# Optimization experiments

Hardware: AMD Instinct MI355X
Metric: run time of the kernel (lower is better)

Reference implementation:

```python
"""Hybrid bidirectional encoder trunk: DEPTH layers of parallel head groups.

Each layer: adaLN(c) shift/scale/gate -> pre-RMSNorm -> ONE combined input projection whose
columns are partitioned among three token-mixer head groups (multi-head latent attention,
2-D neighbourhood attention, differential attention) plus a SiLU gate path per group ->
per-group mixing -> gated branch outputs concatenated -> ONE output projection -> gated residual.

Inputs:  x (BATCH, SEQ, D_MODEL) f32, c (BATCH, D_MODEL) f32, per-layer weights stacked on a
leading DEPTH axis.  Output: (BATCH, SEQ, D_MODEL).
"""
import math
import jax, jax.numpy as jnp
from jax import lax

D_MODEL = 1024
BATCH = 8
SEQ = 4096
DEPTH = 2

GRID_W = 64
EPS = 1e-6
ROPE_THETA = 10000.0
Q_BLOCK = 128

MLA_HEADS = 6
MLA_NOPE = 64
MLA_ROPE = 32
MLA_V = 64
MLA_QK = MLA_NOPE + MLA_ROPE
Q_LORA = 256
KV_LORA = 128
MLA_WIDTH = MLA_HEADS * MLA_V

NA_HEADS = 6
NA_DIM = 64
NA_WIDTH = NA_HEADS * NA_DIM
NA_KR_MAX = 8
NA_KC = 16

DIFF_HEADS = 4
DIFF_QK = 32
DIFF_V = 2 * DIFF_QK
DIFF_WIDTH = DIFF_HEADS * DIFF_V

MIX_WIDTH = MLA_WIDTH + NA_WIDTH + DIFF_WIDTH

IN_SIZES = (Q_LORA, KV_LORA, MLA_ROPE, 3 * NA_WIDTH, 3 * DIFF_WIDTH, MLA_WIDTH, NA_WIDTH, DIFF_WIDTH)
N_IN = sum(IN_SIZES)
IN_SPLITS = tuple(sum(IN_SIZES[:i + 1]) for i in range(len(IN_SIZES) - 1))


def rms_norm(x, g):
    xf = x.astype(jnp.float32)
    y = xf * lax.rsqrt(jnp.mean(xf * xf, axis=-1, keepdims=True) + EPS)
    return (y * g.astype(jnp.float32)).astype(x.dtype)


def rope_tables(seq_len, dim):
    inv = ROPE_THETA ** (-jnp.arange(0, dim, 2, dtype=jnp.float32) / dim)
    ang = jnp.arange(seq_len, dtype=jnp.float32)[:, None] * inv[None, :]
    return jnp.cos(ang), jnp.sin(ang)


def apply_rope(x, cos, sin):
    half = x.shape[-1] // 2
    shape = (1, x.shape[1]) + (1,) * (x.ndim - 3) + (half,)
    cs, sn = cos.reshape(shape), sin.reshape(shape)
    xf = x.astype(jnp.float32)
    x1, x2 = xf[..., :half], xf[..., half:]
    return jnp.concatenate([x1 * cs - x2 * sn, x2 * cs + x1 * sn], axis=-1).astype(x.dtype)


def blocked_attention(q, k, v, scale):
    B, S, H, d = q.shape
    dv = v.shape[-1]
    nb = S // Q_BLOCK
    qb = q.reshape(B, nb, Q_BLOCK, H, d).transpose(1, 0, 2, 3, 4)

    def one(qi):
        s = jnp.einsum('bqhd,bkhd->bhqk', qi, k, preferred_element_type=jnp.float32) * scale
        p = jax.nn.softmax(s, axis=-1)
        return jnp.einsum('bhqk,bkhe->bqhe', p.astype(v.dtype), v)

    out = lax.map(one, qb)
    return out.transpose(1, 0, 2, 3, 4).reshape(B, S, H, dv)


def blocked_diff_attention(q, k, v, lam, scale):
    B, S, H, _, d = q.shape
    dv = v.shape[-1]
    nb = S // Q_BLOCK
    qb = q.reshape(B, nb, Q_BLOCK, H, 2, d).transpose(1, 0, 2, 3, 4, 5)

    def one(qi):
        s = jnp.einsum('bqhnd,bkhnd->bhnqk', qi, k, preferred_element_type=jnp.float32) * scale
        p = jax.nn.softmax(s, axis=-1)
        a = p[:, :, 0] - lam * p[:, :, 1]
        return jnp.einsum('bhqk,bkhe->bqhe', a.astype(v.dtype), v)

    out = lax.map(one, qb)
    return out.transpose(1, 0, 2, 3, 4).reshape(B, S, H, dv)


def neighborhood_attention(q, k, v, rpb, scale):
    B, S, H, d = q.shape
    rows = S // GRID_W
    kr = min(NA_KR_MAX, rows)
    kc = NA_KC
    qg = q.reshape(B, rows, GRID_W, H, d)
    kg = k.reshape(B, rows, GRID_W, H, d)
    vg = v.reshape(B, rows, GRID_W, H, d)
    col = jnp.arange(GRID_W)
    col_start = jnp.clip(col - kc // 2, 0, GRID_W - kc)
    col_idx = col_start[:, None] + jnp.arange(kc)[None, :]
    dc = col_idx - col[:, None] + (NA_KC - 1)

    def one(r):
        r0 = jnp.clip(r - kr // 2, 0, rows - kr)
        q_r = lax.dynamic_index_in_dim(qg, r, axis=1, keepdims=False)
        k_r = lax.dynamic_slice_in_dim(kg, r0, kr, axis=1)[:, :, col_idx]
        v_r = lax.dynamic_slice_in_dim(vg, r0, kr, axis=1)[:, :, col_idx]
        dr = r0 + jnp.arange(kr) - r + (NA_KR_MAX - 1)
        bias = rpb[:, dr[:, None, None], dc[None, :, :]]
        s = jnp.einsum('bchd,brcjhd->bhcrj', q_r, k_r, preferred_element_type=jnp.float32) * scale
        s = s + bias.transpose(0, 2, 1, 3)[None].astype(jnp.float32)
        p = jax.nn.softmax(s.reshape(B, H, GRID_W, kr * kc), axis=-1).reshape(B, H, GRID_W, kr, kc)
        return jnp.einsum('bhcrj,brcjhd->bchd', p.astype(v.dtype), v_r)

    out = lax.map(one, jnp.arange(rows))
    return out.transpose(1, 0, 2, 3, 4).reshape(B, S, H, d)


def hybrid_layer(x, c, layer_idx, ada_w, ada_b, norm_g, w_in, q_lat_g, w_uq, kv_lat_g, w_ukv,
                 mla_q_g, mla_k_g, na_q_g, na_k_g, na_rpb, diff_q_g, diff_k_g,
                 lam_q1, lam_k1, lam_q2, lam_k2, subln_g, w_out,
                 cos_mla, sin_mla, cos_diff, sin_diff):
    B, S, _ = x.shape
    mod = jax.nn.silu(c) @ ada_w + ada_b
    shift, scale, gate = jnp.split(mod, 3, axis=-1)
    h = rms_norm(x, norm_g) * (1.0 + scale[:, None, :]) + shift[:, None, :]

    proj = h @ w_in
    c_q, c_kv, k_pe, na_qkv, diff_qkv, g_mla, g_na, g_diff = jnp.split(proj, IN_SPLITS, axis=-1)

    q = (rms_norm(c_q, q_lat_g) @ w_uq).reshape(B, S, MLA_HEADS, MLA_QK)
    kv = (rms_norm(c_kv, kv_lat_g) @ w_ukv).reshape(B, S, MLA_HEADS, MLA_NOPE + MLA_V)
    k_nope, v_mla = kv[..., :MLA_NOPE], kv[..., MLA_NOPE:]
    k = jnp.concatenate([k_nope, jnp.broadcast_to(k_pe[:, :, None, :], (B, S, MLA_HEADS, MLA_ROPE))], axis=-1)
    q = rms_norm(q, mla_q_g)
    k = rms_norm(k, mla_k_g)
    q = jnp.concatenate([q[..., :MLA_NOPE], apply_rope(q[..., MLA_NOPE:], cos_mla, sin_mla)], axis=-1)
    k = jnp.concatenate([k[..., :MLA_NOPE], apply_rope(k[..., MLA_NOPE:], cos_mla, sin_mla)], axis=-1)
    o_mla = blocked_attention(q, k, v_mla, MLA_QK ** -0.5).reshape(B, S, MLA_WIDTH)

    qn, kn, vn = jnp.split(na_qkv, 3, axis=-1)
    qn = rms_norm(qn.reshape(B, S, NA_HEADS, NA_DIM), na_q_g)
    kn = rms_norm(kn.reshape(B, S, NA_HEADS, NA_DIM), na_k_g)
    vn = vn.reshape(B, S, NA_HEADS, NA_DIM)
    o_na = neighborhood_attention(qn, kn, vn, na_rpb, NA_DIM ** -0.5).reshape(B, S, NA_WIDTH)

    qd, kd, vd = jnp.split(diff_qkv, 3, axis=-1)
    qd = apply_rope(rms_norm(qd.reshape(B, S, DIFF_HEADS, 2, DIFF_QK), diff_q_g), cos_diff, sin_diff)
    kd = apply_rope(rms_norm(kd.reshape(B, S, DIFF_HEADS, 2, DIFF_QK), diff_k_g), cos_diff, sin_diff)
    vd = vd.reshape(B, S, DIFF_HEADS, DIFF_V)
    lam_init = 0.8 - 0.6 * math.exp(-0.3 * layer_idx)
    f32 = jnp.float32
    lam = (jnp.exp(jnp.sum(lam_q1.astype(f32) * lam_k1.astype(f32)))
           - jnp.exp(jnp.sum(lam_q2.astype(f32) * lam_k2.astype(f32))) + lam_init)
    o_d = blocked_diff_attention(qd, kd, vd, lam, DIFF_QK ** -0.5)
    o_d = (rms_norm(o_d, subln_g) * (1.0 - lam_init)).reshape(B, S, DIFF_WIDTH)

    y = jnp.concatenate([o_mla * jax.nn.silu(g_mla),
                         o_na * jax.nn.silu(g_na),
                         o_d * jax.nn.silu(g_diff)], axis=-1) @ w_out
    return x + gate[:, None, :] * y


def setup_inputs(seed: int = 0) -> dict:
    key = jax.random.key(seed)
    ks = jax.random.split(key, 24)
    f32 = jnp.float32
    L = DEPTH

    def nrm(k, shape, s):
        return jax.random.normal(k, shape, f32) * s

    def gain(k, shape):
        return 1.0 + 0.05 * jax.random.normal(k, shape, f32)

    return {
        "x": jax.random.normal(ks[0], (BATCH, SEQ, D_MODEL), f32),
        "c": jax.random.normal(ks[1], (BATCH, D_MODEL), f32),
        "ada_w": nrm(ks[2], (L, D_MODEL, 3 * D_MODEL), 0.5 * D_MODEL ** -0.5),
        "ada_b": nrm(ks[3], (L, 3 * D_MODEL), 0.02),
        "norm_g": gain(ks[4], (L, D_MODEL)),
        "w_in": nrm(ks[5], (L, D_MODEL, N_IN), D_MODEL ** -0.5),
        "q_lat_g": gain(ks[6], (L, Q_LORA)),
        "w_uq": nrm(ks[7], (L, Q_LORA, MLA_HEADS * MLA_QK), Q_LORA ** -0.5),
        "kv_lat_g": gain(ks[8], (L, KV_LORA)),
        "w_ukv": nrm(ks[9], (L, KV_LORA, MLA_HEADS * (MLA_NOPE + MLA_V)), KV_LORA ** -0.5),
        "mla_q_g": gain(ks[10], (L, MLA_QK)),
        "mla_k_g": gain(ks[11], (L, MLA_QK)),
        "na_q_g": gain(ks[12], (L, NA_DIM)),
        "na_k_g": gain(ks[13], (L, NA_DIM)),
        "na_rpb": nrm(ks[14], (L, NA_HEADS, 2 * NA_KR_MAX - 1, 2 * NA_KC - 1), 0.1),
        "diff_q_g": gain(ks[15], (L, DIFF_QK)),
        "diff_k_g": gain(ks[16], (L, DIFF_QK)),
        "lam_q1": nrm(ks[17], (L, DIFF_QK), 0.1),
        "lam_k1": nrm(ks[18], (L, DIFF_QK), 0.1),
        "lam_q2": nrm(ks[19], (L, DIFF_QK), 0.1),
        "lam_k2": nrm(ks[20], (L, DIFF_QK), 0.1),
        "subln_g": gain(ks[21], (L, DIFF_V)),
        "w_out": nrm(ks[22], (L, MIX_WIDTH, D_MODEL), MIX_WIDTH ** -0.5),
    }


def reference(x, c, ada_w, ada_b, norm_g, w_in, q_lat_g, w_uq, kv_lat_g, w_ukv,
              mla_q_g, mla_k_g, na_q_g, na_k_g, na_rpb, diff_q_g, diff_k_g,
              lam_q1, lam_k1, lam_q2, lam_k2, subln_g, w_out):
    S = x.shape[1]
    cos_mla, sin_mla = rope_tables(S, MLA_ROPE)
    cos_diff, sin_diff = rope_tables(S, DIFF_QK)
    h = x
    for i in range(DEPTH):
        h = hybrid_layer(h, c, i, ada_w[i], ada_b[i], norm_g[i], w_in[i], q_lat_g[i], w_uq[i],
                         kv_lat_g[i], w_ukv[i], mla_q_g[i], mla_k_g[i], na_q_g[i], na_k_g[i],
                         na_rpb[i], diff_q_g[i], diff_k_g[i], lam_q1[i], lam_k1[i], lam_q2[i],
                         lam_k2[i], subln_g[i], w_out[i], cos_mla, sin_mla, cos_diff, sin_diff)
    return h
```

## Files before the change

kernel.hip:

```cpp
#include <hip/hip_runtime.h>
#include <hip/hip_cooperative_groups.h>
#include <cstdio>
namespace cg = cooperative_groups;

typedef unsigned short u16;
using bf16x8 = __attribute__((ext_vector_type(8))) short;
using f32x16 = __attribute__((ext_vector_type(16))) float;
using u32x4  = __attribute__((ext_vector_type(4))) unsigned;
using u32x2  = __attribute__((ext_vector_type(2))) unsigned;

#define USE_COOP 1
#define REPS 1, 1, 1, 1, 1, 1

constexpr int D = 1024, NB = 8, S = 4096, M = NB * S, NL = 2;
constexpr int NIN = 3360, NINP = 3456, NP = 2336;
constexpr int NPS = 2368;
constexpr float EPS = 1e-6f;
constexpr float LOG2E = 1.4426950408889634f;

constexpr int C_CQ = 0, C_CKV = 256, C_KPE = 384, C_NAQ = 416, C_NAK = 800, C_NAV = 1184, C_DQ = 1568, C_DK = 1824, C_DV = 2080;

constexpr int XCD_BAR_WORDS_C = 3456;
constexpr size_t OFF_WIN  = 0;
constexpr size_t SZ_WIN   = (size_t)NL * NINP * 1024 * 2;
constexpr size_t OFF_WUQ  = OFF_WIN + SZ_WIN;
constexpr size_t SZ_WUQ   = (size_t)NL * 640 * 256 * 2;
constexpr size_t OFF_WUKV = OFF_WUQ + SZ_WUQ;
constexpr size_t SZ_WUKV  = (size_t)NL * 768 * 128 * 2;
constexpr size_t OFF_WOUT = OFF_WUKV + SZ_WUKV;
constexpr size_t SZ_WOUT  = (size_t)NL * 1024 * 1024 * 2;
constexpr size_t OFF_MOD  = OFF_WOUT + SZ_WOUT;
constexpr size_t SZ_MOD   = (size_t)NL * NB * 3072 * 4;
constexpr size_t OFF_LAM  = OFF_MOD + SZ_MOD;
constexpr size_t SZ_LAM   = 256;
constexpr size_t OFF_ROPE = OFF_LAM + SZ_LAM;
constexpr size_t SZ_ROPE  = (size_t)S * 16 * 8;
constexpr size_t OFF_A    = OFF_ROPE + SZ_ROPE;
constexpr size_t SZ_QRAW  = (size_t)M * 576 * 2;
constexpr size_t SZ_KVRAW = (size_t)M * 768 * 2;
constexpr size_t SZ_A     = SZ_QRAW + SZ_KVRAW;
constexpr size_t OFF_PROJ = OFF_A + SZ_A;
constexpr size_t SZ_PROJ  = (size_t)M * NPS * 2;
constexpr size_t OFF_KMLA = OFF_PROJ + SZ_PROJ;
constexpr size_t SZ_KMLA  = (size_t)NB * 6 * S * 96 * 2;
constexpr size_t OFF_VMLA = OFF_KMLA + SZ_KMLA;
constexpr size_t SZ_VMLA  = (size_t)NB * 6 * 64 * S * 2;
constexpr size_t OFF_VNA  = OFF_VMLA + SZ_VMLA;
constexpr size_t SZ_VNA   = SZ_VMLA;
constexpr size_t OFF_VD   = OFF_VNA + SZ_VNA;
constexpr size_t SZ_VD    = (size_t)NB * 4 * 64 * S * 2;
constexpr size_t OFF_MIX  = OFF_VD + SZ_VD;
constexpr size_t SZ_MIX   = (size_t)M * 1024 * 2;
constexpr size_t OFF_BAR  = OFF_MIX + SZ_MIX;
constexpr size_t SZ_BAR   = (size_t)XCD_BAR_WORDS_C * 4;
constexpr size_t WS_TOTAL = OFF_BAR + SZ_BAR;
static_assert(WS_TOTAL <= (size_t)512 * 1024 * 1024, "workspace too large");

constexpr int SMEM_BYTES = 110592;
constexpr int NT = 512;

struct Params {
  const float *x, *c, *ada_w, *ada_b, *norm_g, *w_in, *q_lat_g, *w_uq, *kv_lat_g, *w_ukv, *mla_q_g, *mla_k_g,
      *na_q_g, *na_k_g, *na_rpb, *diff_q_g, *diff_k_g, *lam_q1, *lam_k1, *lam_q2, *lam_k2, *subln_g, *w_out;
  float* out;
  char* ws;
  int phase_lo, phase_hi;
  int reps[6];
};

typedef __bf16 bf16x2_t __attribute__((ext_vector_type(2)));
typedef float f32x2_t __attribute__((ext_vector_type(2)));
__device__ __forceinline__ unsigned cvtpk(float lo, float hi) {
  f32x2_t f = {lo, hi};
  bf16x2_t b = __builtin_convertvector(f, bf16x2_t);
  return __builtin_bit_cast(unsigned, b);
}
__device__ __forceinline__ float bflo(unsigned w) { return __uint_as_float(w << 16); }
__device__ __forceinline__ float bfhi(unsigned w) { return __uint_as_float(w & 0xffff0000u); }
__device__ __forceinline__ float silu_f(float v) { return v / (1.f + __expf(-v)); }
__device__ __forceinline__ f32x16 mfma(bf16x8 a, bf16x8 b, f32x16 c) { return __builtin_amdgcn_mfma_f32_32x32x16_bf16(a, b, c, 0, 0, 0); }
__device__ __forceinline__ int crow(int reg, int h) { return (reg & 3) + 8 * (reg >> 2) + 4 * h; }

__device__ __forceinline__ void transpose_tile(const float* __restrict__ src, int K, int N, const float* __restrict__ gain,
                               u16* __restrict__ dst, int kt, int nt, float* lds) {
  const int tid = threadIdx.x;
  for (int i = tid; i < 4096; i += NT) {
    int kk = i >> 6, nn = i & 63;
    int k = kt * 64 + kk, n = nt * 64 + nn;
    float v = (n < N) ? src[(size_t)k * N + n] : 0.f;
    if (gain) v *= gain[k];
    lds[kk * 65 + nn] = v;
  }
  __syncthreads();
  for (int i = tid; i < 512; i += NT) {
    int nn = i >> 3, kc = i & 7;
    float f[8];
#pragma unroll
    for (int j = 0; j < 8; ++j) f[j] = lds[(kc * 8 + j) * 65 + nn];
    u32x4 w = {cvtpk(f[0], f[1]), cvtpk(f[2], f[3]), cvtpk(f[4], f[5]), cvtpk(f[6], f[7])};
    *(u32x4*)&dst[(size_t)(nt * 64 + nn) * K + kt * 64 + kc * 8] = w;
  }
  __syncthreads();
}

__device__ __forceinline__ void mod_item(const Params& p, int item, char* smem) {
  const int l = item / 48, jt = item % 48;
  const int tid = threadIdx.x, jj = tid & 63, kq = tid >> 6;
  float* sc = (float*)smem;
  float* part = sc + 8192;
  for (int i = tid; i < 8192; i += NT) sc[i] = silu_f(p.c[i]);
  __syncthreads();
  float acc[8];
#pragma unroll
  for (int b = 0; b < 8; ++b) acc[b] = 0.f;
  const float* w = p.ada_w + (size_t)l * 1024 * 3072 + jt * 64 + jj;
#pragma unroll 4
  for (int k = kq * 128; k < kq * 128 + 128; ++k) {
    float wv = w[(size_t)k * 3072];
#pragma unroll
    for (int b = 0; b < 8; ++b) acc[b] += sc[b * 1024 + k] * wv;
  }
#pragma unroll
  for (int b = 0; b < 8; ++b) part[(kq * 8 + b) * 64 + jj] = acc[b];
  __syncthreads();
  float* mod = (float*)(p.ws + OFF_MOD);
  for (int i = tid; i < 512; i += NT) {
    int b = i >> 6, j = i & 63;
    float v = 0.f;
#pragma unroll
    for (int q = 0; q < 8; ++q) v += part[(q * 8 + b) * 64 + j];
    v += p.ada_b[l * 3072 + jt * 64 + j];
    mod[((size_t)l * NB + b) * 3072 + jt * 64 + j] = v;
  }
  __syncthreads();
}

__device__ __forceinline__ void rope_item(const Params& p, int item) {
  const int e = item * NT + threadIdx.x;
  const int s = e >> 4, i = e & 15;
  double inv = 1.0;
  for (int j = 0; j < i; ++j) inv *= 0.5623413251903491;
// ... 107 lines not shown
  const int lrow = tid >> 3, lkc = tid & 7;
  const u16* Ap = A + (size_t)(m0 + lrow) * lda + lkc * 8;
  const u16* Bp = Bt + (size_t)(n0 + lrow) * ldb + lkc * 8;
#define GLOAD(RA, RB, kt) { _Pragma("unroll") for (int i = 0; i < 4; ++i) RA[i] = *(const u32x4*)(Ap + (size_t)(i * 64) * lda + (kt) * 64); \
                            _Pragma("unroll") for (int i = 0; i < 2; ++i) RB[i] = *(const u32x4*)(Bp + (size_t)(i * 64) * ldb + (kt) * 64); }
#define SSTORE(RA, RB, buf) { _Pragma("unroll") for (int i = 0; i < 4; ++i) *(u32x4*)&As[(buf) * STAGE + (lrow + i * 64) * LDT + lkc * 8] = RA[i]; \
                              _Pragma("unroll") for (int i = 0; i < 2; ++i) *(u32x4*)&Bs[(buf) * STAGE + (lrow + i * 64) * LDT + lkc * 8] = RB[i]; }
  auto compute = [&](int buf) {
    const u16* as = As + buf * STAGE + (wm * 64 + r) * LDT + h * 8;
    const u16* bs = Bs + buf * STAGE + (wn * 64 + r) * LDT + h * 8;
#pragma unroll
    for (int ks = 0; ks < 4; ++ks) {
      bf16x8 a0 = *(const bf16x8*)(as + ks * 16);
      bf16x8 a1 = *(const bf16x8*)(as + 32 * LDT + ks * 16);
      bf16x8 b0 = *(const bf16x8*)(bs + ks * 16);
      bf16x8 b1 = *(const bf16x8*)(bs + 32 * LDT + ks * 16);
      acc[0][0] = mfma(a0, b0, acc[0][0]);
      acc[0][1] = mfma(a0, b1, acc[0][1]);
      acc[1][0] = mfma(a1, b0, acc[1][0]);
      acc[1][1] = mfma(a1, b1, acc[1][1]);
    }
  };
  GLOAD(ra0, rb0, 0);
  SSTORE(ra0, rb0, 0);
  GLOAD(ra1, rb1, 1);
  __syncthreads();
#pragma unroll
  for (int kt = 0; kt < nk; kt += 2) {
    if (kt + 2 < nk) GLOAD(ra0, rb0, kt + 2);
    compute(0);
    SSTORE(ra1, rb1, 1);
    __syncthreads();
    if (kt + 3 < nk) GLOAD(ra1, rb1, kt + 3);
    compute(1);
    if (kt + 2 < nk) SSTORE(ra0, rb0, 0);
    __syncthreads();
  }
#undef GLOAD
#undef SSTORE
  if (STAGED) {
    u16* Cw = (u16*)smem + wave * (64 * 72);
    const bool odd = lane & 1;
#pragma unroll
    for (int mb = 0; mb < 2; ++mb)
#pragma unroll
      for (int nb = 0; nb < 2; ++nb) {
        const int cl = nb * 32 + r;
        const int gcol = n0 + wn * 64 + cl;
#pragma unroll
        for (int q = 0; q < 16; q += 2) {
          const float a = tr(gcol, acc[mb][nb][q]), b = tr(gcol, acc[mb][nb][q + 1]);
          const float x = odd ? a : b;
          const float y = __int_as_float(__builtin_amdgcn_update_dpp(0, __float_as_int(x), 0xB1, 0xF, 0xF, true));
          const unsigned pk = odd ? cvtpk(y, b) : cvtpk(a, y);
          const int rl = mb * 32 + crow(q, h) + (odd ? 1 : 0);
          *(unsigned*)&Cw[rl * 72 + (cl & ~1)] = pk;
        }
      }
    __syncthreads();
#pragma unroll
    for (int i = 0; i < 8; ++i) {
      const int id = lane + i * 64;
      const int row = id >> 3, ch = id & 7;
      u32x4 v = *(const u32x4*)&Cw[row * 72 + ch * 8];
      u16* d = dstf(m0 + wm * 64 + row, n0 + wn * 64 + ch * 8);
      if (d) *(u32x4*)d = v;
    }
    __syncthreads();
  } else {
#pragma unroll
    for (int mb = 0; mb < 2; ++mb)
#pragma unroll
      for (int nb = 0; nb < 2; ++nb) {
        const int col = n0 + wn * 64 + nb * 32 + r;
#pragma unroll
        for (int q = 0; q < 16; ++q) {
          const int row = m0 + wm * 64 + mb * 32 + crow(q, h);
          epi(row, col, acc[mb][nb][q]);
        }
      }
  }
}

__shared__ int s_vb;
__device__ __forceinline__ int vblock() { return s_vb; }

__device__ __forceinline__ void phase_gemm1(const Params& p, int l, char* smem) {
  const u16* A = (const u16*)(p.ws + OFF_A);
  const u16* Bt = (const u16*)(p.ws + OFF_WIN) + (size_t)l * NINP * 1024;
  u16* proj = (u16*)(p.ws + OFF_PROJ);
  u16* mix = (u16*)(p.ws + OFF_MIX);
  for (int t = vblock(); t < 128 * 27; t += gridDim.x) {
    const int mt = t / 27, nt = t % 27;
    gemm_tile<true, 16>(A, 1024, Bt, 1024, mt * 256, nt * 128, smem,
      [&](int col, float v) { return (col >= NP) ? silu_f(v) : v; },
      [&](int row, int col8) -> u16* { return (col8 < NP) ? proj + (size_t)row * NPS + col8 : ((col8 < NIN) ? mix + (size_t)row * 1024 + (col8 - NP) : (u16*)nullptr); },
      [&](int, int, float) {});
  }
}

__device__ __forceinline__ void phase_upproj(const Params& p, int l, char* smem) {
  const u16* proj = (const u16*)(p.ws + OFF_PROJ);
  u16* qraw = (u16*)(p.ws + OFF_A);
  u16* kvraw = (u16*)(p.ws + OFF_A + SZ_QRAW);
  const u16* wuq = (const u16*)(p.ws + OFF_WUQ) + (size_t)l * 640 * 256;
  const u16* wukv = (const u16*)(p.ws + OFF_WUKV) + (size_t)l * 768 * 128;
  for (int t = vblock(); t < 128 * 11; t += gridDim.x) {
    const int mt = t / 11, nt = t % 11;
    if (nt < 5) {
      gemm_tile<true, 4>(proj + C_CQ, NPS, wuq, 256, mt * 256, nt * 128, smem,
        [&](int, float v) { return v; },
        [&](int row, int col8) -> u16* { return (col8 < 576) ? qraw + (size_t)row * 576 + col8 : (u16*)nullptr; },
        [&](int, int, float) {});
    } else {
      gemm_tile<true, 2>(proj + C_CKV, NPS, wukv, 128, mt * 256, (nt - 5) * 128, smem,
        [&](int, float v) { return v; },
        [&](int row, int col8) -> u16* { return kvraw + (size_t)row * 768 + col8; },
        [&](int, int, float) {});
    }
  }
}

__device__ __forceinline__ void phase_gemm2(const Params& p, int l, char* smem, bool dry) {
  const u16* A = (const u16*)(p.ws + OFF_MIX);
  const u16* Bt = (const u16*)(p.ws + OFF_WOUT) + (size_t)l * 1024 * 1024;
  const float* xin = (l == 0) ? p.x : p.out;
  const float* gate = (const float*)(p.ws + OFF_MOD) + (size_t)l * NB * 3072 + 2048;
  float* out = p.out;
  for (int t = vblock(); t < 128 * 8; t += gridDim.x) {
    const int mt = t / 8, nt = t % 8;
    const int b = (mt * 256) / S;
    const float* gb = gate + (size_t)b * 3072;
    gemm_tile<false, 16>(A, 1024, Bt, 1024, mt * 256, nt * 128, smem,
      [&](int, float v) { return v; }, [&](int, int) -> u16* { return nullptr; },
      [&](int row, int col, float v) {
        const size_t idx = (size_t)row * 1024 + col;
        float o = xin[idx] + gb[col] * v;
        if (!dry) out[idx] = o;
      });
  }
}

template <int N8>
__device__ __forceinline__ void ld_bf16(const u16* __restrict__ ptr, float* v, float sc) {
#pragma unroll
  for (int c = 0; c < N8; ++c) {
    u32x4 w = *(const u32x4*)(ptr + c * 8);
#pragma unroll
    for (int j = 0; j < 4; ++j) { v[c * 8 + 2 * j] = bflo(w[j]) * sc; v[c * 8 + 2 * j + 1] = bfhi(w[j]) * sc; }
  }
}
template <int N8>
__device__ __forceinline__ void st_bf16v(u16* __restrict__ ptr, const float* v) {
#pragma unroll
  for (int c = 0; c < N8; ++c) {
    u32x4 w = {cvtpk(v[c * 8 + 0], v[c * 8 + 1]), cvtpk(v[c * 8 + 2], v[c * 8 + 3]), cvtpk(v[c * 8 + 4], v[c * 8 + 5]), cvtpk(v[c * 8 + 6], v[c * 8 + 7])};
    *(u32x4*)(ptr + c * 8) = w;
  }
}
typedef const float __attribute__((address_space(4))) * cfptr;
template <int N8, bool ROPE>
__device__ __forceinline__ void unit_proc(u32x4* w, float sc0, float sc1, const float* __restrict__ g_, const float2* __restrict__ cs, float outscale) {
  cfptr g = (cfptr)g_;
  constexpr int DD = N8 * 8;
  constexpr int NR = ROPE ? N8 - 4 : N8;
  float ss = 0.f;
#pragma unroll
  for (int c = 0; c < N8; ++c) {
    const float sc = (c < NR) ? sc0 : sc1;
#pragma unroll
    for (int j = 0; j < 4; ++j) { float a = bflo(w[c][j]) * sc, b = bfhi(w[c][j]) * sc; ss += a * a + b * b; }
  }
  const float rr = rsqrtf(ss * (1.f / DD) + EPS);
#pragma unroll
  for (int c = 0; c < NR; ++c) {
    const float sc = sc0 * rr;
#pragma unroll
    for (int j = 0; j < 4; ++j) {
      float a = bflo(w[c][j]) * sc * g[c * 8 + 2 * j] * outscale, b = bfhi(w[c][j]) * sc * g[c * 8 + 2 * j + 1] * outscale;
      w[c][j] = cvtpk(a, b);
    }
  }
  if (ROPE) {
    float v[32];
    const float sc = sc1 * rr;
#pragma unroll
    for (int c = 0; c < 4; ++c)
#pragma unroll
      for (int j = 0; j < 4; ++j) {
        v[c * 8 + 2 * j] = bflo(w[NR + c][j]) * sc * g[(NR + c) * 8 + 2 * j];
        v[c * 8 + 2 * j + 1] = bfhi(w[NR + c][j]) * sc * g[(NR + c) * 8 + 2 * j + 1];
      }
#pragma unroll
    for (int i = 0; i < 16; ++i) {
      float2 c = cs[i];
      float x1 = v[i], x2 = v[16 + i];
      v[i] = (x1 * c.x - x2 * c.y) * outscale;
      v[16 + i] = (x2 * c.x + x1 * c.y) * outscale;
    }
#pragma unroll
    for (int c = 0; c < 4; ++c)
#pragma unroll
      for (int j = 0; j < 4; ++j) w[NR + c][j] = cvtpk(v[c * 8 + 2 * j], v[c * 8 + 2 * j + 1]);
  }
}
template <int N8>
__device__ __forceinline__ void ldw(const u16* __restrict__ ptr, u32x4* w) {
#pragma unroll
  for (int c = 0; c < N8; ++c) w[c] = *(const u32x4*)(ptr + c * 8);
}
template <int N8>
__device__ __forceinline__ void stw(u16* __restrict__ ptr, const u32x4* w, bool dry) {
  if (dry) return;
#pragma unroll
  for (int c = 0; c < N8; ++c) *(u32x4*)(ptr + c * 8) = w[c];
}
// ... 203 lines not shown
#pragma unroll
        for (int q = 0; q < 16; ++q) {
          const int kc = kb * 32 + crow(q, h);
          const bool valid = (unsigned)(kc - c0) < 16u;
          const int bi = valid ? (dr * 31 + kc - c + 15) : 0;
          const float e = __builtin_amdgcn_exp2f(s[q] + bias_lds[bi]);
          pv[q] = valid ? e : 0.f;
        }
      } else {
#pragma unroll
        for (int q = 0; q < 16; ++q) pv[q] = __builtin_amdgcn_exp2f(s[q]);
      }
      lsum += ((pv[0] + pv[1]) + (pv[2] + pv[3])) + ((pv[4] + pv[5]) + (pv[6] + pv[7])) +
              (((pv[8] + pv[9]) + (pv[10] + pv[11])) + ((pv[12] + pv[13]) + (pv[14] + pv[15])));
      bf16x8 pf[2];
#pragma unroll
      for (int sx = 0; sx < 2; ++sx) {
        u32x4 w = {cvtpk(pv[sx * 8 + 0], pv[sx * 8 + 1]), cvtpk(pv[sx * 8 + 2], pv[sx * 8 + 3]),
                   cvtpk(pv[sx * 8 + 4], pv[sx * 8 + 5]), cvtpk(pv[sx * 8 + 6], pv[sx * 8 + 7])};
        pf[sx] = __builtin_bit_cast(bf16x8, w);
      }
#pragma unroll
      for (int db = 0; db < 2; ++db)
#pragma unroll
        for (int sx = 0; sx < 2; ++sx) {
          O[db] = mfma(vfr[db * 2 + sx], pf[sx], O[db]);
        }
    };
    bf16x8 kfa[NKS], kfb[NKS];
#pragma unroll
    for (int ks = 0; ks < NKS; ++ks) kfa[ks] = *(const bf16x8*)(ks_ + ks * 16);
#pragma unroll 1
    for (int kb = 0; kb < KT / 32; kb += 2) {
      step(kb, kfa, kfb, true);
      step(kb + 1, kfb, kfa, kb + 2 < KT / 32);
    }
  };
  gload(0); sstore(0);
  __syncthreads();
#pragma unroll 1
  for (int t = 0; t < ntiles; ++t) {
    if (t + 1 < ntiles) gload(t + 1);
    bool act = true;
    if (NA) { const int r0 = min(max(rq - 4, 0), 56); const int kr = kr_lo + t; act = (kr >= r0) && (kr < r0 + 8); }
    if (act) compute(t & 1, t);
    if (t + 1 < ntiles) sstore((t + 1) & 1);
    __syncthreads();
  }
}

template <int KT>
__device__ __forceinline__ void diff_pass(const u16* __restrict__ Qw, int ldq, const u16* __restrict__ Kg, int ldk,
                                          const u16* __restrict__ Vt, int ntiles, char* smem, f32x16 (&O0)[2], f32x16 (&O1)[2],
                                          float& l0, float& l1) {
  constexpr int LDK = 72, LDV = KT + 8;
  constexpr int KPT = KT * 8 / NT;
  constexpr int VCH = KT / 8;
  constexpr int VPT = 64 * VCH / NT;
  u16* Ks = (u16*)smem;
  u16* Vs = (u16*)(smem + ATT_VS_OFF);
  const int tid = threadIdx.x, lane = tid & 63, r = lane & 31, h = lane >> 5;
  bf16x8 qf[4];
#pragma unroll
  for (int ks = 0; ks < 4; ++ks) qf[ks] = *(const bf16x8*)&Qw[(size_t)r * ldq + ks * 16 + h * 8];
  u32x4 kreg[KPT], vreg[VPT];
  auto gload = [&](int t) {
#pragma unroll
    for (int i = 0; i < KPT; ++i) { const int c = tid + i * NT; kreg[i] = *(const u32x4*)&Kg[(size_t)(t * KT + (c >> 3)) * ldk + (c & 7) * 8]; }
#pragma unroll
    for (int i = 0; i < VPT; ++i) { const int c = tid + i * NT; vreg[i] = *(const u32x4*)&Vt[(size_t)(c / VCH) * S + t * KT + (c % VCH) * 8]; }
  };
  auto sstore = [&](int buf) {
#pragma unroll
    for (int i = 0; i < KPT; ++i) { const int c = tid + i * NT; *(u32x4*)&Ks[buf * KT * LDK + (c >> 3) * LDK + (c & 7) * 8] = kreg[i]; }
#pragma unroll
    for (int i = 0; i < VPT; ++i) {
      const int c = tid + i * NT; const int row = c / VCH, col = c % VCH;
      *(u32x4*)&Vs[buf * 64 * LDV + row * LDV + col * 8] = vreg[i];
    }
  };
  auto compute = [&](int buf) {
    const u16* ks_ = Ks + buf * KT * LDK + r * LDK + h * 8;
    const u16* vs_ = Vs + buf * 64 * LDV + r * LDV + h * 8;
    auto step = [&](int kb, bf16x8 (&kcur)[4], bf16x8 (&knext)[4], bool pre) {
      if (pre) {
#pragma unroll
        for (int ks = 0; ks < 4; ++ks) knext[ks] = *(const bf16x8*)(ks_ + (kb + 1) * 32 * LDK + ks * 16);
      }
      bf16x8 pf0[2], pf1[2];
      {
        f32x16 s0;
#pragma unroll
        for (int q = 0; q < 16; ++q) s0[q] = 0.f;
        s0 = mfma(kcur[0], qf[0], s0);
        s0 = mfma(kcur[1], qf[1], s0);
        float sum = 0.f;
#pragma unroll
        for (int q = 0; q < 16; ++q) { s0[q] = __builtin_amdgcn_exp2f(s0[q]); sum += s0[q]; }
        l0 += sum;
#pragma unroll
        for (int sx = 0; sx < 2; ++sx) {
          u32x4 w = {cvtpk(s0[sx * 8 + 0], s0[sx * 8 + 1]), cvtpk(s0[sx * 8 + 2], s0[sx * 8 + 3]),
                     cvtpk(s0[sx * 8 + 4], s0[sx * 8 + 5]), cvtpk(s0[sx * 8 + 6], s0[sx * 8 + 7])};
          pf0[sx] = __builtin_bit_cast(bf16x8, w);
        }
      }
      {
        f32x16 s1;
#pragma unroll
        for (int q = 0; q < 16; ++q) s1[q] = 0.f;
        s1 = mfma(kcur[2], qf[2], s1);
        s1 = mfma(kcur[3], qf[3], s1);
        float sum = 0.f;
#pragma unroll
        for (int q = 0; q < 16; ++q) { s1[q] = __builtin_amdgcn_exp2f(s1[q]); sum += s1[q]; }
        l1 += sum;
#pragma unroll
        for (int sx = 0; sx < 2; ++sx) {
          u32x4 w = {cvtpk(s1[sx * 8 + 0], s1[sx * 8 + 1]), cvtpk(s1[sx * 8 + 2], s1[sx * 8 + 3]),
                     cvtpk(s1[sx * 8 + 4], s1[sx * 8 + 5]), cvtpk(s1[sx * 8 + 6], s1[sx * 8 + 7])};
          pf1[sx] = __builtin_bit_cast(bf16x8, w);
        }
      }
#pragma unroll
      for (int db = 0; db < 2; ++db)
#pragma unroll
        for (int sx = 0; sx < 2; ++sx) {
          bf16x8 vf = *(const bf16x8*)(vs_ + db * 32 * LDV + (kb * 2 + sx) * 16);
          O0[db] = mfma(vf, pf0[sx], O0[db]);
          O1[db] = mfma(vf, pf1[sx], O1[db]);
        }
    };
    static_assert(KT == 64, "two steps per tile");
    bf16x8 kfa[4], kfb[4];
#pragma unroll
    for (int ks = 0; ks < 4; ++ks) kfa[ks] = *(const bf16x8*)(ks_ + ks * 16);
    step(0, kfa, kfb, true);
    step(1, kfb, kfa, false);
  };
  gload(0); sstore(0);
  __syncthreads();
#pragma unroll 1
  for (int t = 0; t < ntiles; ++t) {
    if (t + 1 < ntiles) gload(t + 1);
    compute(t & 1);
    if (t + 1 < ntiles) sstore((t + 1) & 1);
    __syncthreads();
  }
}

__device__ __forceinline__ void zeroO(f32x16 (&O)[2], float& ls) {
#pragma unroll
  for (int a = 0; a < 2; ++a)
#pragma unroll
    for (int q = 0; q < 16; ++q) O[a][q] = 0.f;
  ls = 0.f;
}

__device__ __forceinline__ void write_gated(u16* __restrict__ mix, size_t tok, int col0, const f32x16 (&O)[2], int h) {
  u16* rowp = mix + tok * 1024 + col0;
#pragma unroll
  for (int db = 0; db < 2; ++db)
#pragma unroll
    for (int g = 0; g < 4; ++g) {
      u16* ptr = rowp + db * 32 + 8 * g + 4 * h;
      u32x2 gv = *(const u32x2*)ptr;
      u32x2 ov = {cvtpk(O[db][4 * g + 0] * bflo(gv[0]), O[db][4 * g + 1] * bfhi(gv[0])),
                  cvtpk(O[db][4 * g + 2] * bflo(gv[1]), O[db][4 * g + 3] * bfhi(gv[1]))};
      *(u32x2*)ptr = ov;
    }
}

#ifndef ATT_ONLY
#define ATT_ONLY -1
#endif
#define ATT_SEL(i) (ATT_ONLY < 0 || ATT_ONLY == (i))
__device__ __forceinline__ void phase_attn(const Params& p, int l, char* smem, bool dry) {
  const u16* proj = (const u16*)(p.ws + OFF_PROJ);
  const u16* qraw = (const u16*)(p.ws + OFF_A);
  const u16* kmla = (const u16*)(p.ws + OFF_KMLA);
  u16* mix = (u16*)(p.ws + OFF_MIX);
  const int tid = threadIdx.x, lane = tid & 63, wave = tid >> 6, r = lane & 31, h = lane >> 5;
  const float lam = ((const float*)(p.ws + OFF_LAM))[l];
  const float lam_init = (l == 0) ? 0.2f : 0.35550906759096927f;
  float* bias_lds = (float*)(smem + ATT_LDS_END);
  constexpr int N_DIFF = 32 * 16, N_MLA = 48 * 16, N_NA = 48 * 16;
  if (ATT_SEL(0))
#pragma unroll 1
  for (int item = vblock(); item < N_DIFF; item += gridDim.x) {
    f32x16 O[2]; float ls;
    {
      const int bh = item >> 4, qt = item & 15;
      const int b = bh >> 2, hd = bh & 3;
      const size_t tok = (size_t)b * S + qt * 256 + wave * 32 + r;
      const size_t tokw = tok - r;
      const u16* Vt = (const u16*)(p.ws + OFF_VD) + (size_t)(b * 4 + hd) * 64 * S;
      f32x16 O1[2]; float ls1;
      zeroO(O, ls); zeroO(O1, ls1);
      diff_pass<64>(proj + tokw * NPS + C_DQ + hd * 64, NPS, proj + (size_t)b * S * NPS + C_DK + hd * 64, NPS, Vt, S / 64, smem, O, O1, ls, ls1);
      const float* sg = p.subln_g + l * 64;
      {
        const float lt0 = ls + __shfl_xor(ls, 32);
        const float lt1 = ls1 + __shfl_xor(ls1, 32);
        const float inv0 = 1.f / lt0;
        const float inv1 = lam / lt1;
        float ss = 0.f;
#pragma unroll
        for (int db = 0; db < 2; ++db)
#pragma unroll
          for (int q = 0; q < 16; ++q) { float o = O[db][q] * inv0 - O1[db][q] * inv1; O[db][q] = o; ss += o * o; }
        ss += __shfl_xor(ss, 32);
        const float rr = rsqrtf(ss * (1.f / 64.f) + EPS) * (1.f - lam_init);
#pragma unroll
        for (int db = 0; db < 2; ++db)
#pragma unroll
          for (int q = 0; q < 16; ++q) O[db][q] *= rr * sg[db * 32 + crow(q, h)];
      }
      if (!dry) write_gated(mix, tok, 768 + hd * 64, O, h);
    }
  }
  if (ATT_SEL(1))
#pragma unroll 1
  for (int it = vblock(); it < N_MLA; it += gridDim.x) {
    f32x16 O[2]; float ls;
    {
      const int bh = it >> 4, qt = it & 15;
      const int b = bh / 6, hh = bh % 6;
      const size_t tok = (size_t)b * S + qt * 256 + wave * 32 + r;
      const size_t tokw = tok - r;
      zeroO(O, ls);
      attn_pass<96, false, 64>(qraw + tokw * 576 + hh * 96, 576, kmla + (size_t)(b * 6 + hh) * S * 96, 96,
                           (const u16*)(p.ws + OFF_VMLA) + (size_t)(b * 6 + hh) * 64 * S, S / 64, smem, O, ls, 0, 0, 0, nullptr);
      {
        const float lt = ls + __shfl_xor(ls, 32);
        const float inv = 1.f / lt;
#pragma unroll
        for (int db = 0; db < 2; ++db)
#pragma unroll
          for (int q = 0; q < 16; ++q) O[db][q] *= inv;
      }
      if (!dry) write_gated(mix, tok, hh * 64, O, h);
    }
  }
  if (ATT_SEL(2))
#pragma unroll 1
  for (int it = vblock(); it < N_NA; it += gridDim.x) {
    f32x16 O[2]; float ls;
    {
      const int bh = it >> 4, rg = it & 15;
      const int b = bh / 6, hh = bh % 6;
      for (int i = tid; i < 15 * 31; i += NT) bias_lds[i] = p.na_rpb[((size_t)l * 6 + hh) * 465 + i] * LOG2E;
      const int rq = rg * 4 + (wave >> 1);
      const int cbase = (wave & 1) * 32;
      const int kr_lo = min(max(rg * 4 - 4, 0), 56);
      const int kr_hi = min(max(rg * 4 + 3 - 4, 0), 56) + 7;
      const int ntiles = kr_hi - kr_lo + 1;
      const size_t tokw = (size_t)b * S + rq * 64 + cbase;
      const size_t tok = tokw + r;
      zeroO(O, ls);
      attn_pass<64, true, 64>(proj + tokw * NPS + C_NAQ + hh * 64, NPS, proj + ((size_t)b * S + kr_lo * 64) * NPS + C_NAK + hh * 64, NPS,
                          (const u16*)(p.ws + OFF_VNA) + (size_t)(b * 6 + hh) * 64 * S + kr_lo * 64, ntiles, smem, O, ls, rq, kr_lo, cbase, bias_lds);
      {
        const float lt = ls + __shfl_xor(ls, 32);
        const float inv = 1.f / lt;
#pragma unroll
        for (int db = 0; db < 2; ++db)
#pragma unroll
          for (int q = 0; q < 16; ++q) O[db][q] *= inv;
      }
      if (!dry) write_gated(mix, tok, 384 + hh * 64, O, h);
    }
  }
}


#define XB_TMO      128
#define XB_XCNT(j)  (256  + 64 * (j))
#define XB_XSUB(j)  (1280 + 64 * (j))
#define XB_XGEN(j)  (2304 + 64 * (j))
#define XB_TOP      3328
#define XB_TOPGEN   3392
#define XCD_BAR_WORDS 3456
#define XB_SPIN_CAP (1u << 22)
#define LAS __attribute__((address_space(3)))
__device__ __forceinline__ unsigned xb_ld(unsigned* p)              { return __hip_atomic_load(p, __ATOMIC_RELAXED, __HIP_MEMORY_SCOPE_AGENT); }
__device__ __forceinline__ unsigned xb_add(unsigned* p, unsigned v) { return __hip_atomic_fetch_add(p, v, __ATOMIC_RELAXED, __HIP_MEMORY_SCOPE_AGENT); }
__device__ __forceinline__ unsigned xb_xcc_id() { return (unsigned)__builtin_amdgcn_s_getreg((3 << 11) | 20) & 0xFu; }
#define XB_SPIN(cond, bar) do { unsigned _sp = 0; while (cond) { __builtin_amdgcn_s_sleep(1); \
    if ((++_sp & 255u) == 0u) { if (xb_ld(&(bar)[XB_TMO])) break; if (_sp > XB_SPIN_CAP) { atomicAdd(&(bar)[XB_TMO], 1u); break; } } } } while (0)
struct XcdBarrier { unsigned* bar; unsigned x; volatile LAS unsigned* st; };
__device__ __forceinline__ XcdBarrier xcd_barrier_post(unsigned* bar, volatile LAS unsigned* st, unsigned& rank) {
  XcdBarrier b; b.bar = bar; b.x = xb_xcc_id(); b.st = st;
  rank = 0u;
  if (threadIdx.x == 0) rank = xb_add(&bar[XB_XCNT(b.x)], 1u);
  return b;
}
__device__ __forceinline__ void xcd_barrier_complete(unsigned* bar, unsigned x, unsigned& nloc, unsigned& nx) {
  const unsigned G = gridDim.x * gridDim.y * gridDim.z;
  unsigned sum, cnt, mine, sp = 0u;
  for (;;) {
    sum = 0u; cnt = 0u; mine = 0u;
#pragma unroll
    for (unsigned j = 0; j < 16; ++j) { const unsigned c = xb_ld(&bar[XB_XCNT(j)]); sum += c; cnt += (c > 0u) ? 1u : 0u; mine = (j == x) ? c : mine; }
    if (sum == G) break;
    __builtin_amdgcn_s_sleep(1);
    if ((++sp & 255u) == 0u) { if (xb_ld(&bar[XB_TMO])) break; if (sp > XB_SPIN_CAP) { atomicAdd(&bar[XB_TMO], 1u); break; } }
  }
  nloc = mine > 0u ? mine : 1u; nx = cnt > 0u ? cnt : 1u;
}
__device__ __forceinline__ void xcd_barrier(const XcdBarrier& b) {
  asm volatile("s_waitcnt vmcnt(0)" ::: "memory");
  __syncthreads();
  if (threadIdx.x == 0) {
    unsigned* bar = b.bar;
    __builtin_amdgcn_s_waitcnt(0);
    unsigned nloc = b.st[0], nx = b.st[1];
    if (nloc == 0u) { xcd_barrier_complete(bar, b.x, nloc, nx); b.st[0] = nloc; b.st[1] = nx; }
    const unsigned old = xb_add(&bar[XB_XSUB(b.x)], 1u);
    const unsigned gen = old / nloc;
    if (old + 1u == (gen + 1u) * nloc) {
      __builtin_amdgcn_fence(__ATOMIC_RELEASE, "agent");
      asm volatile("s_waitcnt vmcnt(0)" ::: "memory");
      const unsigned og = xb_add(&bar[XB_TOP], 1u);
      const unsigned tg = og / nx;
      if (og + 1u == (tg + 1u) * nx) xb_add(&bar[XB_TOPGEN], 1u);
      else XB_SPIN(xb_ld(&bar[XB_TOPGEN]) == tg, bar);
      __builtin_amdgcn_fence(__ATOMIC_ACQUIRE, "agent");
      xb_add(&bar[XB_XGEN(b.x)], 1u);
      asm volatile("s_waitcnt vmcnt(0)" ::: "memory");
    } else {
      XB_SPIN(xb_ld(&bar[XB_XGEN(b.x)]) == gen, bar);
      __builtin_amdgcn_fence(__ATOMIC_ACQUIRE, "agent");
      asm volatile("s_waitcnt vmcnt(0)" ::: "memory");
    }
  }
  __syncthreads();
}

__device__ __forceinline__ void set_vblock(const XcdBarrier& b, unsigned rank) {
  if (threadIdx.x == 0) {
    unsigned pre = 0u, tot = 0u;
#pragma unroll
    for (unsigned j = 0; j < 16; ++j) { const unsigned c = xb_ld(&b.bar[XB_XCNT(j)]); pre += (j < b.x) ? c : 0u; tot += c; }
    s_vb = (tot == gridDim.x) ? (int)(pre + rank) : (int)blockIdx.x;
  }
  __syncthreads();
}

#ifndef ONLY
#define ONLY -1
#endif
template <int PH>
__device__ __forceinline__ void run_phase(const Params& p, char* smem) {
  if (PH == 0) { if (ONLY < 0 || ONLY == 9) phase_prep(p, smem); return; }
  constexpr int l = (PH - 1) / 6, sub = (PH - 1) % 6;
  const int nrep = p.reps[sub];
#pragma unroll 1
  for (int rep = 0; rep < nrep; ++rep) {
    const bool dry = rep + 1 < nrep;
    if (sub == 0) { if (ONLY < 0 || ONLY == 0) phase_norm(p, l); }
    else if (sub == 1) { if (ONLY < 0 || ONLY == 1) phase_gemm1(p, l, smem); }
    else if (sub == 2) { if (ONLY < 0 || ONLY == 2) phase_upproj(p, l, smem); }
    else if (sub == 3) { if (ONLY < 0 || ONLY == 3) phase_post(p, l, smem, dry); }
    else if (sub == 4) { if (ONLY < 0 || ONLY == 4) phase_attn(p, l, smem, dry); }
    else { if (ONLY < 0 || ONLY == 5) phase_gemm2(p, l, smem, dry); }
  }
}
// ... 52 lines not shown
```

Before: 2.859 ms.

## Stage big GEMM tiles via direct global-to-LDS loads with triple buffering

Adds a GEMM tile routine that uses global_load_lds_dwordx4 to copy A and B tiles straight into an XOR-swizzled LDS layout, with three buffers and vmcnt-based waits. It replaces the register-staged GEMM in the input and output projections. LDS use per block rises to hold the third stage, which may lower occupancy. The attention inner loop is also changed to read K fragments directly from LDS inside a plain loop instead of manually double-buffering them in registers.

Measured after the change: 2.813 ms. No clear change (-1.6%).

```diff
diff --git a/kernel.hip b/kernel.hip
--- a/kernel.hip
+++ b/kernel.hip
@@ -8,6 +8,7 @@
 using f32x16 = __attribute__((ext_vector_type(16))) float;
 using u32x4  = __attribute__((ext_vector_type(4))) unsigned;
 using u32x2  = __attribute__((ext_vector_type(2))) unsigned;
+#define LAS __attribute__((address_space(3)))
 
 #define USE_COOP 1
 #define REPS 1, 1, 1, 1, 1, 1
@@ -56,7 +57,7 @@
 constexpr size_t WS_TOTAL = OFF_BAR + SZ_BAR;
 static_assert(WS_TOTAL <= (size_t)512 * 1024 * 1024, "workspace too large");
 
-constexpr int SMEM_BYTES = 110592;
+constexpr int SMEM_BYTES = 147456;
 constexpr int NT = 512;
 
 struct Params {
@@ -330,6 +331,128 @@
   }
 }
 
+template <bool STAGED, int NK, class Tr, class Dst, class Epi>
+__device__ __forceinline__ void gemm_tile_glds(const u16* __restrict__ A, int lda, const u16* __restrict__ Bt, int ldb,
+                                               int m0, int n0, char* smem, Tr tr, Dst dstf, Epi epi) {
+  constexpr int STAGE_B = (256 + 128) * 128;
+  const int tid = threadIdx.x, lane = tid & 63, wave = tid >> 6;
+  const int wm = wave >> 1, wn = wave & 1;
+  const int r = lane & 31, h = lane >> 5;
+  f32x16 acc[2][2];
+#pragma unroll
+  for (int i = 0; i < 2; ++i)
+#pragma unroll
+    for (int j = 0; j < 2; ++j)
+#pragma unroll
+      for (int q = 0; q < 16; ++q) acc[i][j][q] = 0.f;
+  const int srow = tid >> 3, sslot = tid & 7;
+  const int scol = (sslot ^ ((srow >> 1) & 7)) * 8;
+  const u16* Ap = A + (size_t)(m0 + srow) * lda + scol;
+  const u16* Bp = Bt + (size_t)(n0 + srow) * ldb + scol;
+  const unsigned lds0 = (unsigned)__builtin_amdgcn_readfirstlane((int)((unsigned)(size_t)(const volatile LAS void*)smem + (unsigned)(tid >> 6) * 1024u));
+  auto stage = [&](int kt, int buf) {
+#pragma unroll
+    for (int i = 0; i < 4; ++i) {
+      const void* g = (const void*)(Ap + (size_t)(i * 64) * lda + kt * 64);
+      const unsigned d = lds0 + (unsigned)(buf * STAGE_B + i * 8192);
+      unsigned keep;
+      asm volatile("s_mov_b32 %0, m0\n\ts_mov_b32 m0, %2\n\ts_nop 0\n\tglobal_load_lds_dwordx4 %1, off\n\ts_mov_b32 m0, %0" : "=&s"(keep) : "v"(g), "s"(d) : "memory");
+    }
+#pragma unroll
+    for (int i = 0; i < 2; ++i) {
+      const void* g = (const void*)(Bp + (size_t)(i * 64) * ldb + kt * 64);
+      const unsigned d = lds0 + (unsigned)(buf * STAGE_B + 32768 + i * 8192);
+      unsigned keep;
+      asm volatile("s_mov_b32 %0, m0\n\ts_mov_b32 m0, %2\n\ts_nop 0\n\tglobal_load_lds_dwordx4 %1, off\n\ts_mov_b32 m0, %0" : "=&s"(keep) : "v"(g), "s"(d) : "memory");
+    }
+  };
+  const int arow0 = wm * 64 + r, brow0 = wn * 64 + r;
+  const int asw0 = (arow0 >> 1) & 7, asw1 = ((arow0 + 32) >> 1) & 7;
+  const int bsw0 = (brow0 >> 1) & 7, bsw1 = ((brow0 + 32) >> 1) & 7;
+  auto compute = [&](int buf) {
+    const char* as = smem + buf * STAGE_B;
+    const char* bs = as + 32768;
+    bf16x8 fa0[2], fa1[2], fb0[2], fb1[2];
+    auto ldfrag = [&](int ks, int s) {
+      const int c = ks * 2 + h;
+      fa0[s] = *(const bf16x8*)(as + arow0 * 128 + ((c ^ asw0) << 4));
+      fa1[s] = *(const bf16x8*)(as + (arow0 + 32) * 128 + ((c ^ asw1) << 4));
+      fb0[s] = *(const bf16x8*)(bs + brow0 * 128 + ((c ^ bsw0) << 4));
+      fb1[s] = *(const bf16x8*)(bs + (brow0 + 32) * 128 + ((c ^ bsw1) << 4));
+    };
+    ldfrag(0, 0);
+#pragma unroll
+    for (int ks = 0; ks < 4; ++ks) {
+      if (ks + 1 < 4) ldfrag(ks + 1, (ks + 1) & 1);
+      __builtin_amdgcn_sched_barrier(0);
+      const int s = ks & 1;
+      acc[0][0] = mfma(fa0[s], fb0[s], acc[0][0]);
+      acc[0][1] = mfma(fa0[s], fb1[s], acc[0][1]);
+      acc[1][0] = mfma(fa1[s], fb0[s], acc[1][0]);
+      acc[1][1] = mfma(fa1[s], fb1[s], acc[1][1]);
+      __builtin_amdgcn_sched_barrier(0);
+    }
+  };
+  stage(0, 0);
+  stage(1, 1);
+#pragma unroll
+  for (int kt = 0; kt < NK; ++kt) {
+    if (kt + 1 < NK) asm volatile("s_waitcnt vmcnt(6)" ::: "memory");
+    else             asm volatile("s_waitcnt vmcnt(0)" ::: "memory");
+    asm volatile("s_waitcnt lgkmcnt(0)" ::: "memory");
+    __builtin_amdgcn_s_barrier();
+    asm volatile("" ::: "memory");
+    if (kt + 2 < NK) stage(kt + 2, (kt + 2) % 3);
+    compute(kt % 3);
+  }
+  asm volatile("s_waitcnt lgkmcnt(0)" ::: "memory");
+  __builtin_amdgcn_s_barrier();
+  asm volatile("" ::: "memory");
+  if (STAGED) {
+    u16* Cw = (u16*)smem + wave * (64 * 72);
+    const bool odd = lane & 1;
+#pragma unroll
+    for (int mb = 0; mb < 2; ++mb)
+#pragma unroll
+      for (int nb = 0; nb < 2; ++nb) {
+        const int cl = nb * 32 + r;
+        const int gcol = n0 + wn * 64 + cl;
+#pragma unroll
+        for (int q = 0; q < 16; q += 2) {
+          const float a = tr(gcol, acc[mb][nb][q]), b = tr(gcol, acc[mb][nb][q + 1]);
+          const float x = odd ? a : b;
+          const float y = __int_as_float(__builtin_amdgcn_update_dpp(0, __float_as_int(x), 0xB1, 0xF, 0xF, true));
+          const unsigned pk = odd ? cvtpk(y, b) : cvtpk(a, y);
+          const int rl = mb * 32 + crow(q, h) + (odd ? 1 : 0);
+          *(unsigned*)&Cw[rl * 72 + (cl & ~1)] = pk;
+        }
+      }
+    __syncthreads();
+#pragma unroll
+    for (int i = 0; i < 8; ++i) {
+      const int id = lane + i * 64;
+      const int row = id >> 3, ch = id & 7;
+      u32x4 v = *(const u32x4*)&Cw[row * 72 + ch * 8];
+      u16* d = dstf(m0 + wm * 64 + row, n0 + wn * 64 + ch * 8);
+      if (d) *(u32x4*)d = v;
+    }
+    __syncthreads();
+  } else {
+#pragma unroll
+    for (int mb = 0; mb < 2; ++mb)
+#pragma unroll
+      for (int nb = 0; nb < 2; ++nb) {
+        const int col = n0 + wn * 64 + nb * 32 + r;
+#pragma unroll
+        for (int q = 0; q < 16; ++q) {
+          const int row = m0 + wm * 64 + mb * 32 + crow(q, h);
+          epi(row, col, acc[mb][nb][q]);
+        }
+      }
+    __syncthreads();
+  }
+}
+
 __shared__ int s_vb;
 __device__ __forceinline__ int vblock() { return s_vb; }
 
@@ -340,7 +463,7 @@
   u16* mix = (u16*)(p.ws + OFF_MIX);
   for (int t = vblock(); t < 128 * 27; t += gridDim.x) {
     const int mt = t / 27, nt = t % 27;
-    gemm_tile<true, 16>(A, 1024, Bt, 1024, mt * 256, nt * 128, smem,
+    gemm_tile_glds<true, 16>(A, 1024, Bt, 1024, mt * 256, nt * 128, smem,
       [&](int col, float v) { return (col >= NP) ? silu_f(v) : v; },
       [&](int row, int col8) -> u16* { return (col8 < NP) ? proj + (size_t)row * NPS + col8 : ((col8 < NIN) ? mix + (size_t)row * 1024 + (col8 - NP) : (u16*)nullptr); },
       [&](int, int, float) {});
@@ -379,7 +502,7 @@
     const int mt = t / 8, nt = t % 8;
     const int b = (mt * 256) / S;
     const float* gb = gate + (size_t)b * 3072;
-    gemm_tile<false, 16>(A, 1024, Bt, 1024, mt * 256, nt * 128, smem,
+    gemm_tile_glds<false, 16>(A, 1024, Bt, 1024, mt * 256, nt * 128, smem,
       [&](int, float v) { return v; }, [&](int, int) -> u16* { return nullptr; },
       [&](int row, int col, float v) {
         const size_t idx = (size_t)row * 1024 + col;
@@ -749,18 +872,15 @@
   auto compute = [&](int buf) {
     const u16* ks_ = Ks + buf * KT * LDK + r * LDK + h * 8;
     const u16* vs_ = Vs + buf * 64 * LDV + r * LDV + h * 8;
-    auto step = [&](int kb, bf16x8 (&kcur)[4], bf16x8 (&knext)[4], bool pre) {
-      if (pre) {
-#pragma unroll
-        for (int ks = 0; ks < 4; ++ks) knext[ks] = *(const bf16x8*)(ks_ + (kb + 1) * 32 * LDK + ks * 16);
-      }
+#pragma unroll 2
+    for (int kb = 0; kb < KT / 32; ++kb) {
       bf16x8 pf0[2], pf1[2];
       {
         f32x16 s0;
 #pragma unroll
         for (int q = 0; q < 16; ++q) s0[q] = 0.f;
-        s0 = mfma(kcur[0], qf[0], s0);
-        s0 = mfma(kcur[1], qf[1], s0);
+        s0 = mfma(*(const bf16x8*)(ks_ + kb * 32 * LDK + 0), qf[0], s0);
+        s0 = mfma(*(const bf16x8*)(ks_ + kb * 32 * LDK + 16), qf[1], s0);
         float sum = 0.f;
 #pragma unroll
         for (int q = 0; q < 16; ++q) { s0[q] = __builtin_amdgcn_exp2f(s0[q]); sum += s0[q]; }
@@ -776,8 +896,8 @@
         f32x16 s1;
 #pragma unroll
         for (int q = 0; q < 16; ++q) s1[q] = 0.f;
-        s1 = mfma(kcur[2], qf[2], s1);
-        s1 = mfma(kcur[3], qf[3], s1);
+        s1 = mfma(*(const bf16x8*)(ks_ + kb * 32 * LDK + 32), qf[2], s1);
+        s1 = mfma(*(const bf16x8*)(ks_ + kb * 32 * LDK + 48), qf[3], s1);
         float sum = 0.f;
 #pragma unroll
         for (int q = 0; q < 16; ++q) { s1[q] = __builtin_amdgcn_exp2f(s1[q]); sum += s1[q]; }
@@ -797,13 +917,7 @@
           O0[db] = mfma(vf, pf0[sx], O0[db]);
           O1[db] = mfma(vf, pf1[sx], O1[db]);
         }
-    };
-    static_assert(KT == 64, "two steps per tile");
-    bf16x8 kfa[4], kfb[4];
-#pragma unroll
-    for (int ks = 0; ks < 4; ++ks) kfa[ks] = *(const bf16x8*)(ks_ + ks * 16);
-    step(0, kfa, kfb, true);
-    step(1, kfb, kfa, false);
+    }
   };
   gload(0); sstore(0);
   __syncthreads();
@@ -949,7 +1063,6 @@
 #define XB_TOPGEN   3392
 #define XCD_BAR_WORDS 3456
 #define XB_SPIN_CAP (1u << 22)
-#define LAS __attribute__((address_space(3)))
 __device__ __forceinline__ unsigned xb_ld(unsigned* p)              { return __hip_atomic_load(p, __ATOMIC_RELAXED, __HIP_MEMORY_SCOPE_AGENT); }
 __device__ __forceinline__ unsigned xb_add(unsigned* p, unsigned v) { return __hip_atomic_fetch_add(p, v, __ATOMIC_RELAXED, __HIP_MEMORY_SCOPE_AGENT); }
 __device__ __forceinline__ unsigned xb_xcc_id() { return (unsigned)__builtin_amdgcn_s_getreg((3 << 11) | 20) & 0xFu; }
```
